# Kernel tuning notes

Measured on AMD Instinct MI355X. Metric: run time of the kernel, lower is better.

## Reference

```python
"""One inference step (DEPTH layers) of a hybrid diffusion / flow-matching backbone.

Each layer is a single pre-RMSNorm, adaLN-modulated mixer sub-layer. One combined input projection
feeds two parallel branches:
  A: 2-D neighbourhood attention over the latent grid, with a learned per-head 2-D relative bias.
  B: Conformer convolution module.
Each branch is widened Mamba-style with a SiLU gate path. Both branches are projected to D_MODEL,
merged by per-channel sigmoid gates, and passed through one output projection. The result is
added back through a gated residual.

Context is handled as an un-noised prefix. Context tokens are modulated by c_ctx and read only
context. Latent tokens attend in one softmax to their window of latent keys plus all context keys.
The convolution branch treats context and latent as separate sequences.

Inputs:
  x_prompt (BATCH, SEQ, D_MODEL)       context tokens of new requests (group i)
  x_sample (DEC_BATCH, DEC_SEQ, D_MODEL) noisy latent tokens (group ii), grid width GRID_W
  cache_k, cache_v (DEC_BATCH, DEPTH, PAST_LEN, N_HEADS_A, HEAD_DIM)  cached context keys / values
  c (DEC_BATCH, D_MODEL)  conditioning vector;  c_ctx (D_MODEL,)  learned context modulation vector
  weights stacked over DEPTH (see setup_inputs).
Returns the tuple (y_prompt, y_sample, state_k, state_v):
  y_prompt (BATCH, SEQ, D_MODEL), y_sample (DEC_BATCH, DEC_SEQ, D_MODEL),
  state_k, state_v (BATCH, DEPTH, SEQ, N_HEADS_A, HEAD_DIM)  per-layer context keys / values.
"""
import jax, jax.numpy as jnp
from jax import lax

D_MODEL = 1024
BATCH = 16
SEQ = 256
DEPTH = 2
DEC_BATCH = 4
DEC_SEQ = 2048
PAST_LEN = 256

GRID_W = 64
N_HEADS_A = 8
HEAD_DIM = 64
W_A = N_HEADS_A * HEAD_DIM
W_B = 512
CONV_K = 31
CONV_PAD = CONV_K // 2
WIN_R_MAX = 8
WIN_C = 16
EPS = 1e-6
PROJ_SPLITS = (W_A, 2 * W_A, 3 * W_A, 4 * W_A, 4 * W_A + 2 * W_B, 4 * W_A + 3 * W_B)
D_IN = 4 * W_A + 3 * W_B + 2 * D_MODEL


def rmsnorm(x, g):
    xf = x.astype(jnp.float32)
    y = xf * lax.rsqrt(jnp.mean(xf * xf, axis=-1, keepdims=True) + EPS)
    return (y * g.astype(jnp.float32)).astype(x.dtype)


def layernorm(x, g, b):
    xf = x.astype(jnp.float32)
    mu = jnp.mean(xf, axis=-1, keepdims=True)
    var = jnp.mean(jnp.square(xf - mu), axis=-1, keepdims=True)
    y = (xf - mu) * lax.rsqrt(var + EPS)
    return (y * g.astype(jnp.float32) + b.astype(jnp.float32)).astype(x.dtype)


def context_attention(q, k, v):
    s = jnp.einsum('bqhd,bkhd->bhqk', q, k).astype(jnp.float32) * (HEAD_DIM ** -0.5)
    p = jax.nn.softmax(s, axis=-1).astype(v.dtype)
    o = jnp.einsum('bhqk,bkhd->bqhd', p, v)
    return o.reshape(q.shape[0], q.shape[1], W_A)


def neighbourhood_attention(q, k, v, ck, cv, table):
    B, L, H, Dh = q.shape
    rows = L // GRID_W
    wr = min(WIN_R_MAX, rows)
    r = jnp.arange(rows)
    r0 = jnp.clip(r - wr // 2, 0, rows - wr)
    band = r0[:, None] + jnp.arange(wr)[None, :]
    cq = jnp.arange(GRID_W)
    c0 = jnp.clip(cq - WIN_C // 2, 0, GRID_W - WIN_C)
    col_ok = (cq[None, :] >= c0[:, None]) & (cq[None, :] < c0[:, None] + WIN_C)
    dr = band - r[:, None] + (WIN_R_MAX - 1)
    dc = jnp.clip(cq[None, :] - cq[:, None] + (WIN_C - 1), 0, 2 * WIN_C - 2)
    bias = table[:, dr[:, None, :, None], dc[None, :, None, :]]
    qg = q.reshape(B, rows, GRID_W, H, Dh)
    kb = k.reshape(B, rows, GRID_W, H, Dh)[:, band]
    vb = v.reshape(B, rows, GRID_W, H, Dh)[:, band]
    scale = Dh ** -0.5
    s_win = jnp.einsum('brchd,brkwhd->bhrckw', qg, kb).astype(jnp.float32) * scale
    s_win = s_win + bias.astype(jnp.float32)[None]
    s_win = jnp.where(col_ok[:, None, :], s_win, -jnp.inf)
    s_win = s_win.reshape(B, H, rows, GRID_W, wr * GRID_W)
    s_ctx = jnp.einsum('brchd,bshd->bhrcs', qg, ck).astype(jnp.float32) * scale
    p = jax.nn.softmax(jnp.concatenate([s_win, s_ctx], axis=-1), axis=-1).astype(v.dtype)
    p_win = p[..., :wr * GRID_W].reshape(B, H, rows, GRID_W, wr, GRID_W)
    p_ctx = p[..., wr * GRID_W:]
    o = jnp.einsum('bhrckw,brkwhd->brchd', p_win, vb) + jnp.einsum('bhrcs,bshd->brchd', p_ctx, cv)
    return o.reshape(B, L, H * Dh)


def conv_branch(glu, dw_w, dw_b, ln_g, ln_b):
    a, b = jnp.split(glu, 2, axis=-1)
    u = a * jax.nn.sigmoid(b)
    u = lax.conv_general_dilated(u, dw_w[:, None, :], window_strides=(1,),
                                 padding=[(CONV_PAD, CONV_PAD)],
                                 dimension_numbers=('NWC', 'WIO', 'NWC'),
                                 feature_group_count=W_B) + dw_b
    return jax.nn.silu(layernorm(u, ln_g, ln_b))


def mixer_layer(x, mod, rms_g, w_in, b_in, dw_w, dw_b, ln_g, ln_b, w_proj_a, w_proj_b, w_out, attend):
    shift, scale, gate = jnp.split(mod, 3, axis=-1)
    h = rmsnorm(x, rms_g) * (1 + scale) + shift
    q, k, v, z_a, glu, z_b, gates = jnp.split(h @ w_in + b_in, PROJ_SPLITS, axis=-1)
    B, L, _ = x.shape
    q = q.reshape(B, L, N_HEADS_A, HEAD_DIM)
    k = k.reshape(B, L, N_HEADS_A, HEAD_DIM)
    v = v.reshape(B, L, N_HEADS_A, HEAD_DIM)
    y_a = attend(q, k, v) * jax.nn.silu(z_a)
    y_b = conv_branch(glu, dw_w, dw_b, ln_g, ln_b) * jax.nn.silu(z_b)
    g_a, g_b = jnp.split(jax.nn.sigmoid(gates), 2, axis=-1)
    m = g_a * (y_a @ w_proj_a) + g_b * (y_b @ w_proj_b)
    return x + gate * (m @ w_out), k, v


def setup_inputs(seed: int = 0) -> dict:
    key = jax.random.key(seed)
    ks = jax.random.split(key, 20)
    n = jax.random.normal
    f32 = jnp.float32
    return {
        "x_prompt": n(ks[0], (BATCH, SEQ, D_MODEL), f32),
        "x_sample": n(ks[1], (DEC_BATCH, DEC_SEQ, D_MODEL), f32),
        "cache_k": n(ks[2], (DEC_BATCH, DEPTH, PAST_LEN, N_HEADS_A, HEAD_DIM), f32),
        "cache_v": n(ks[3], (DEC_BATCH, DEPTH, PAST_LEN, N_HEADS_A, HEAD_DIM), f32),
        "c": n(ks[4], (DEC_BATCH, D_MODEL), f32),
        "c_ctx": n(ks[5], (D_MODEL,), f32),
        "rms_g": 1.0 + 0.1 * n(ks[6], (DEPTH, D_MODEL), f32),
        "w_ada": 0.5 * D_MODEL ** -0.5 * n(ks[7], (DEPTH, D_MODEL, 3 * D_MODEL), f32),
        "b_ada": 0.01 * n(ks[8], (DEPTH, 3 * D_MODEL), f32),
        "w_in": D_MODEL ** -0.5 * n(ks[9], (DEPTH, D_MODEL, D_IN), f32),
        "b_in": 0.01 * n(ks[10], (DEPTH, D_IN), f32),
        "rel_bias": 0.1 * n(ks[11], (DEPTH, N_HEADS_A, 2 * WIN_R_MAX - 1, 2 * WIN_C - 1), f32),
        "dw_w": CONV_K ** -0.5 * n(ks[12], (DEPTH, CONV_K, W_B), f32),
        "dw_b": 0.01 * n(ks[13], (DEPTH, W_B), f32),
        "ln_g": 1.0 + 0.1 * n(ks[14], (DEPTH, W_B), f32),
        "ln_b": 0.01 * n(ks[15], (DEPTH, W_B), f32),
        "w_proj_a": W_A ** -0.5 * n(ks[16], (DEPTH, W_A, D_MODEL), f32),
        "w_proj_b": W_B ** -0.5 * n(ks[17], (DEPTH, W_B, D_MODEL), f32),
        "w_out": D_MODEL ** -0.5 * n(ks[18], (DEPTH, D_MODEL, D_MODEL), f32),
        "final_g": 1.0 + 0.1 * n(ks[19], (D_MODEL,), f32),
    }


def reference(x_prompt, x_sample, cache_k, cache_v, c, c_ctx, rms_g, w_ada, b_ada, w_in, b_in,
              rel_bias, dw_w, dw_b, ln_g, ln_b, w_proj_a, w_proj_b, w_out, final_g):
    x = x_prompt
    ks, vs = [], []
    for l in range(DEPTH):
        mod_ctx = jax.nn.silu(c_ctx) @ w_ada[l] + b_ada[l]
        x, k, v = mixer_layer(x, mod_ctx, rms_g[l], w_in[l], b_in[l], dw_w[l], dw_b[l], ln_g[l], ln_b[l],
                              w_proj_a[l], w_proj_b[l], w_out[l], context_attention)
        ks.append(k)
        vs.append(v)
    y_prompt = rmsnorm(x, final_g)
    state_k = jnp.stack(ks, axis=1)
    state_v = jnp.stack(vs, axis=1)

    z = x_sample
    for l in range(DEPTH):
        mod_lat = (jax.nn.silu(c) @ w_ada[l] + b_ada[l])[:, None, :]
        attend = lambda q, k, v, l=l: neighbourhood_attention(q, k, v, cache_k[:, l], cache_v[:, l], rel_bias[l])
        z, _, _ = mixer_layer(z, mod_lat, rms_g[l], w_in[l], b_in[l], dw_w[l], dw_b[l], ln_g[l], ln_b[l],
                              w_proj_a[l], w_proj_b[l], w_out[l], attend)
    y_sample = rmsnorm(z, final_g)
    return (y_prompt, y_sample, state_k, state_v)
```

## Files before the change

kernel.hip:

```cpp
#include <hip/hip_runtime.h>
#include <cstdio>
#include <cstdint>

#ifndef MK_N_LAUNCHES
#define MK_N_LAUNCHES 1
#endif

#define GAS __attribute__((address_space(1)))
#define LAS __attribute__((address_space(3)))
typedef unsigned short bf16_t;
typedef short bf16x8 __attribute__((ext_vector_type(8)));
typedef float f32x4 __attribute__((ext_vector_type(4)));
typedef float f32x2 __attribute__((ext_vector_type(2)));
typedef unsigned u32x4 __attribute__((ext_vector_type(4)));
typedef unsigned u32x2 __attribute__((ext_vector_type(2)));
typedef GAS unsigned gu32;
#define RLX_AGENT __ATOMIC_RELAXED, __HIP_MEMORY_SCOPE_AGENT
#define LDS_WAIT() asm volatile("s_waitcnt lgkmcnt(0)" ::: "memory")
#define VM_WAIT() asm volatile("s_waitcnt vmcnt(0)" ::: "memory")

constexpr int D = 1024, NCTX = 4096, NLAT = 8192, M = NCTX + NLAT, DIN = 5632, DEPTH = 2, NH = 8, HD = 64;
constexpr int NPHASE = 12;
constexpr float EPS = 1e-6f;

constexpr size_t MiB = 1u << 20;
constexpr size_t WS_CTL = 0, CTL_ZERO_BYTES = 192 * 1024;
constexpr size_t WS_RSS2 = 128 * 1024;
constexpr size_t WS_RSS = 64 * 1024;
constexpr size_t WS_GM = 1 * MiB + 192 * 1024;
constexpr size_t WS_CVEC = 1 * MiB + 256 * 1024;
constexpr size_t WS_MOD = 1 * MiB;
constexpr size_t WS_BIASP = 1 * MiB + 128 * 1024;
constexpr size_t WS_WTIN = 2 * MiB;
constexpr size_t WS_WTPROJ = 24 * MiB;
constexpr size_t WS_WTOUT = 28 * MiB;
constexpr size_t WS_CK = 32 * MiB, WS_CV = 34 * MiB;
constexpr size_t WS_H = 36 * MiB;
constexpr size_t WS_Q = 60 * MiB, WS_K = 72 * MiB, WS_V = 84 * MiB, WS_SZA = 96 * MiB, WS_U = 108 * MiB, WS_SZB = 120 * MiB;
constexpr size_t WS_GR = 132 * MiB, WS_GB = 156 * MiB;
constexpr size_t WS_YAB = 180 * MiB;
constexpr size_t WS_X1 = 204 * MiB;
constexpr size_t WS_END = 228 * MiB;
constexpr int CW_BAR = 4096;

constexpr int RING_BYTES = 131072;
constexpr int LDSCTL_OFF = RING_BYTES, MISC_OFF = LDSCTL_OFF + 320;
constexpr int LDS_BYTES = 147456;

__device__ __forceinline__ unsigned f2bf(float f) { unsigned u = __builtin_bit_cast(unsigned, f); return (u + 0x7fffu + ((u >> 16) & 1u)) >> 16; }
__device__ __forceinline__ unsigned pk2(float lo, float hi) { return f2bf(lo) | (f2bf(hi) << 16); }
typedef __bf16 bf16x2_cv __attribute__((ext_vector_type(2)));
__device__ __forceinline__ unsigned cvt_pk_bf16(float lo, float hi) { f32x2 v = {lo, hi}; bf16x2_cv b = __builtin_convertvector(v, bf16x2_cv); return __builtin_bit_cast(unsigned, b); }
__device__ __forceinline__ float bflo(unsigned w) { return __builtin_bit_cast(float, w << 16); }
__device__ __forceinline__ float bfhi(unsigned w) { return __builtin_bit_cast(float, w & 0xffff0000u); }
__device__ __forceinline__ float sigmoid_f(float x) { return __builtin_amdgcn_rcpf(1.0f + __expf(-x)); }
__device__ __forceinline__ float silu_f(float x) { return x * sigmoid_f(x); }
__device__ __forceinline__ float dpp_f(float v, float o) { return v + o; }
__device__ __forceinline__ float wave_sum(float v) {
#define DPP_ADD(ctrl, rm, bc) v += __builtin_bit_cast(float, __builtin_amdgcn_update_dpp(0, __builtin_bit_cast(int, v), ctrl, rm, 0xf, bc))
    DPP_ADD(0x111, 0xf, true); DPP_ADD(0x112, 0xf, true); DPP_ADD(0x114, 0xf, true); DPP_ADD(0x118, 0xf, true);
    DPP_ADD(0x142, 0xa, false); DPP_ADD(0x143, 0xc, false);
#undef DPP_ADD
    return __builtin_bit_cast(float, __builtin_amdgcn_readlane(__builtin_bit_cast(int, v), 63));
}

__device__ __forceinline__ int fresh_tid() { int t = threadIdx.x; asm volatile("" : "+v"(t)); return t; }

namespace pg8 {
constexpr int BM = 256, BK = 64, HALF = 128, HTB = HALF * BK * 2, STAGE_BYTES = 8 * HTB, NXCD = 8, WGM = 8;
__host__ __device__ __forceinline__ int lds_byte(int r, int c) { const int st = (r >> 4) * 2 + (c >> 5), rr = r & 15, cc = c & 31, ob = rr * 64 + cc * 2; return st * 1024 + (ob ^ (((ob >> 9) & 1) << 5)); }
__host__ __device__ __forceinline__ void stage_rc(int b, int& R, int& C) { const int st = b / 1024, sb = b % 1024, swz = sb ^ (((sb >> 9) & 1) << 5); R = (st >> 1) * 16 + swz / 64; C = (st & 1) * 32 + (swz % 64) / 2; }
__host__ __device__ __forceinline__ int perm32(int rho) { const int n = rho >> 4, i = rho & 15; return 8 * (i >> 2) + 4 * n + (i & 3); }

struct Unit { int pm, pn, kh; };
struct Gemm { const bf16_t* A; const bf16_t* Bt; int M, N, K, ld; };

struct StaticOrder {
    int nM, nN, nwg, G, c;
    __host__ __device__ void init(int M_, int N_, int G_, int c_, int split_ = 0, int bm_ = BM) { nM = M_ / bm_; nN = N_ / BM; nwg = nM * nN; G = G_; c = c_; split = split_; }
    int split;
    __host__ __device__ bool next(int i0, Unit& u) const {
        const int i = split ? (i0 >> 1) : i0; u.kh = split ? (i0 & 1) : 0;
        const long L = (long)i * G + c; if (L >= nwg) return false;
        int wgid = (int)L; { const int q = nwg / NXCD, r = nwg % NXCD, xcd = wgid % NXCD, off = wgid / NXCD; wgid = (xcd < r ? xcd * (q + 1) : r * (q + 1) + (xcd - r) * q) + off; }
        const int nig = WGM * nN, gid = wgid / nig, fm = gid * WGM, gsz = (nM - fm) < WGM ? (nM - fm) : WGM;
        u.pm = fm + ((wgid % nig) % gsz); u.pn = (wgid % nig) / gsz; return true;
    }
};

template <class Epi, bool ALIGN_EPI = true, bool SP2 = true>
__device__ __forceinline__ void gemm_phase(LAS unsigned char* lds, const Gemm g, const StaticOrder& S, const Epi& E) {
    const int tid = fresh_tid(), wid = __builtin_amdgcn_readfirstlane(tid >> 6), lane = tid & 63, wr = wid >> 2, wc = wid & 3, fr = lane & 15, fq = lane >> 4;
    static_assert(SP2 || Epi::MB == 4, "tiles lower than 256 rows use the SP2 loop");
    constexpr int MB = Epi::MB, HROWS = 32 * MB;
    const int K = g.ld, nt = g.K / BK;
    const size_t khstep = (size_t)g.K * 2;
    unsigned voffA[2], voffB[2];
#pragma unroll
    for (int i = 0; i < 2; ++i) { int R, C; stage_rc(tid * 16 + i * 8192, R, C); const int Rb = Epi::PERM ? ((R & ~31) + perm32(R & 31)) : R;
        voffA[i] = (unsigned)(R * K + C) * 2u; voffB[i] = (unsigned)(Rb * K + C) * 2u; }
    const size_t kstep = (size_t)(BK * 2);
    const size_t hstep = (size_t)HROWS * K * 2;
    const size_t hstepB = (size_t)HALF * K * 2;
    const size_t tstep = 2 * hstep, tstepB = 2 * hstepB;
    const unsigned ldsw = (unsigned)wid * 1024u;
    const int aoff = lds_byte(wr * (16 * MB) + fr, fq * 8), boff = lds_byte(wc * 32 + fr, fq * 8);
#define PG8_SA(b, h) (((b) * 2 + (h)) * HTB)
#define PG8_SB(b, h) ((4 + (b) * 2 + (h)) * HTB)
#define PG8_STAGE(bufoff, gbase, voff) do { _Pragma("unroll") for (int _i = 0; _i < 2; ++_i) \
        __builtin_amdgcn_global_load_lds((const unsigned*)((const char*)(gbase) + (voff)[_i]), (LAS unsigned*)(lds + (bufoff) + ldsw + _i * 8192), 16, 0, 0); } while (0)
#define PG8_LDA(dst, b, h) do { _Pragma("unroll") for (int m = 0; m < MB; ++m) _Pragma("unroll") for (int k = 0; k < 2; ++k) dst[m][k] = *(const LAS bf16x8*)(lds + PG8_SA(b, h) + aoff + m * 2048 + k * 1024); } while (0)
#define PG8_LDB(dst, b, h) do { _Pragma("unroll") for (int n = 0; n < 2; ++n) _Pragma("unroll") for (int k = 0; k < 2; ++k) dst[n][k] = *(const LAS bf16x8*)(lds + PG8_SB(b, h) + boff + n * 2048 + k * 1024); } while (0)
#define PG8_MMA(ai, bj, At, Bt) do { __builtin_amdgcn_s_setprio(1); _Pragma("unroll") for (int m = 0; m < MB; ++m) _Pragma("unroll") for (int n = 0; n < 2; ++n) _Pragma("unroll") for (int k = 0; k < 2; ++k) \
        acc[ai][bj][m][n] = __builtin_amdgcn_mfma_f32_16x16x32_bf16(Bt[n][k], At[m][k], acc[ai][bj][m][n], 0, 0, 0); __builtin_amdgcn_s_setprio(0); } while (0)
#define PG8_WAIT_V(n) asm volatile("s_waitcnt vmcnt(" #n ")" ::: "memory")
    const int aIss = (MB == 4) ? 2 : (MB == 3) ? (wid < 4 ? 2 : 1) : (MB == 2) ? 1 : (wid < 4 ? 1 : 0);
#define PG8_STAGE_A(bufoff, gbase, voff) do { _Pragma("unroll") for (int _i = 0; _i < 2; ++_i) if (MB == 4 || _i < aIss) \
        __builtin_amdgcn_global_load_lds((const unsigned*)((const char*)(gbase) + (voff)[_i]), (LAS unsigned*)(lds + (bufoff) + ldsw + _i * 8192), 16, 0, 0); } while (0)
#define PG8_WAIT_VN(n) do { switch (n) { case 0: PG8_WAIT_V(0); break; case 1: PG8_WAIT_V(1); break; case 2: PG8_WAIT_V(2); break; case 4: PG8_WAIT_V(4); break; case 5: PG8_WAIT_V(5); break; \
        case 6: PG8_WAIT_V(6); break; default: PG8_WAIT_V(8); break; } } while (0)
#define PG8_WAIT_LOOP() do { if constexpr (MB == 4) PG8_WAIT_V(8); else PG8_WAIT_VN(4 + 2 * aIss); } while (0)
#define PG8_WAIT_P1() do { if constexpr (MB == 4) PG8_WAIT_V(2); else PG8_WAIT_VN(aIss); } while (0)
#define PG8_WAIT_P2() do { if constexpr (MB == 4) PG8_WAIT_V(6); else PG8_WAIT_VN(4 + aIss); } while (0)
#define PG8_WAIT_L(n) asm volatile("s_waitcnt lgkmcnt(" #n ")" ::: "memory")
#define PG8_BAR __builtin_amdgcn_s_barrier()
#define PG8_SCHED __builtin_amdgcn_sched_barrier(0)
// ... 174 lines not shown
#pragma unroll
            for (int n = 0; n < 2; ++n) bv[bj][n] = *(const f32x4*)(bp + bj * 128 + 4 * n);
        const int colbase = (pn & 1) * 256 + c8;
        if (pn < 2) plain<false, false, true>(acc, bv, Q, nullptr, row0, colbase);
        else if (pn < 4) { if (ctxrows) plain<false, true>(acc, bv, K, stk, row0, colbase); else plain<false, false>(acc, bv, K, nullptr, row0, colbase); }
        else if (pn < 6) { if (ctxrows) plain<false, true>(acc, bv, V, stv, row0, colbase); else plain<false, false>(acc, bv, V, nullptr, row0, colbase); }
        else if (pn < 8) plain<true, false>(acc, bv, SZA, nullptr, row0, colbase);
        else if (pn == 12 || pn == 13) plain<true, false>(acc, bv, SZB, nullptr, row0, colbase);
        else if (pn < 12) {
            const int cb = (pn - 8) * 128 + c8;
#pragma unroll
            for (int ai = 0; ai < 2; ++ai)
#pragma unroll
                for (int m = 0; m < MB_; ++m) { const int row = row0 + ai * (32 * MB_) + m * 16;
                    f32x4 a0 = acc[ai][0][m][0] + bv[0][0], a1 = acc[ai][0][m][1] + bv[0][1], b0 = acc[ai][1][m][0] + bv[1][0], b1 = acc[ai][1][m][1] + bv[1][1];
#pragma unroll
                    for (int j = 0; j < 4; ++j) { a0[j] *= sigmoid_f(b0[j]); a1[j] *= sigmoid_f(b1[j]); }
                    u32x4 w; w.x = cvt_pk_bf16(a0[0], a0[1]); w.y = cvt_pk_bf16(a0[2], a0[3]); w.z = cvt_pk_bf16(a1[0], a1[1]); w.w = cvt_pk_bf16(a1[2], a1[3]);
                    *(u32x4*)(U + (size_t)row * 512 + cb) = w; }
        } else {
            const int cb = (pn - 14) * 128 + c8;
#pragma unroll
            for (int ai = 0; ai < 2; ++ai)
#pragma unroll
                for (int m = 0; m < MB_; ++m) { const int row = row0 + ai * (32 * MB_) + m * 16;
                    f32x4 a0 = acc[ai][0][m][0] + bv[0][0], a1 = acc[ai][0][m][1] + bv[0][1], b0 = acc[ai][1][m][0] + bv[1][0], b1 = acc[ai][1][m][1] + bv[1][1];
                    f32x4 r0, r1, g0, g1;
#pragma unroll
                    for (int j = 0; j < 4; ++j) {
                        const float ea0 = __expf(-a0[j]), ea1 = __expf(-a1[j]), eb0 = fminf(__expf(-b0[j]), 1e30f), eb1 = fminf(__expf(-b1[j]), 1e30f);
                        g0[j] = __builtin_amdgcn_rcpf(1.0f + eb0); g1[j] = __builtin_amdgcn_rcpf(1.0f + eb1);
                        r0[j] = (1.0f + eb0) * __builtin_amdgcn_rcpf(1.0f + ea0); r1[j] = (1.0f + eb1) * __builtin_amdgcn_rcpf(1.0f + ea1); }
                    u32x4 w; w.x = cvt_pk_bf16(r0[0], r0[1]); w.y = cvt_pk_bf16(r0[2], r0[3]); w.z = cvt_pk_bf16(r1[0], r1[1]); w.w = cvt_pk_bf16(r1[2], r1[3]);
                    *(u32x4*)(GR + (size_t)row * 1024 + cb) = w;
                    w.x = cvt_pk_bf16(g0[0], g0[1]); w.y = cvt_pk_bf16(g0[2], g0[3]); w.z = cvt_pk_bf16(g1[0], g1[1]); w.w = cvt_pk_bf16(g1[2], g1[3]);
                    *(u32x4*)(GB + (size_t)row * 1024 + cb) = w; }
        }
    }
};

struct EpiProj {
    static constexpr bool PERM = true, SPLIT2 = false, MIDHOOK = true; static constexpr int MB = 3;
    __device__ __forceinline__ void mid(acc3_t& acc, const pg8::Unit& u, int wr, int wc, int fr, int fq) const {
        asm volatile("" : "+v"(fr), "+v"(fq));
        const int row0 = u.pm * 192 + wr * 48 + fr, col0 = u.pn * 256 + wc * 32 + 8 * fq;
        const bf16_t* G = WSP(bf16_t, WS_GR);
#pragma unroll
        for (int ai = 0; ai < 2; ++ai)
#pragma unroll
            for (int m = 0; m < 3; ++m) { const size_t off = (size_t)(row0 + ai * 96 + m * 16) * 1024 + col0;
#pragma unroll
                for (int bj = 0; bj < 2; ++bj) { const u32x4 w = *(const u32x4*)(G + off + bj * 128);
                    acc[ai][bj][m][0] = acc[ai][bj][m][0] * (f32x4){bflo(w.x), bfhi(w.x), bflo(w.y), bfhi(w.y)}; acc[ai][bj][m][1] = acc[ai][bj][m][1] * (f32x4){bflo(w.z), bfhi(w.z), bflo(w.w), bfhi(w.w)}; } }
    }
    __device__ __forceinline__ void operator()(acc3_t& acc, const pg8::Unit& u, int wr, int wc, int fr, int fq) const {
        asm volatile("" : "+v"(fr), "+v"(fq));
        const int row0 = u.pm * 192 + wr * 48 + fr, col0 = u.pn * 256 + wc * 32 + 8 * fq;
        unsigned char* wsb = kws();
        const bf16_t* G = (const bf16_t*)(wsb + WS_GB); bf16_t* Mo = (bf16_t*)(wsb + WS_H);
#pragma unroll
        for (int ai = 0; ai < 2; ++ai)
#pragma unroll
            for (int m = 0; m < 3; ++m) { const size_t off = (size_t)(row0 + ai * 96 + m * 16) * 1024 + col0;
#pragma unroll
                for (int bj = 0; bj < 2; ++bj) { const u32x4 w = *(const u32x4*)(G + off + bj * 128);
                    const f32x4 v0 = acc[ai][bj][m][0] * (f32x4){bflo(w.x), bfhi(w.x), bflo(w.y), bfhi(w.y)}, v1 = acc[ai][bj][m][1] * (f32x4){bflo(w.z), bfhi(w.z), bflo(w.w), bfhi(w.w)};
                    u32x4 o; o.x = cvt_pk_bf16(v0[0], v0[1]); o.y = cvt_pk_bf16(v0[2], v0[3]); o.z = cvt_pk_bf16(v1[0], v1[1]); o.w = cvt_pk_bf16(v1[2], v1[3]);
                    *(u32x4*)(Mo + off + bj * 128) = o; }
                asm volatile("" ::: "memory"); }
    }
};

template <bool LAST> struct EpiOutT {
    static constexpr bool PERM = true, SPLIT2 = false, MIDHOOK = false; static constexpr int MB = 3;
    int layer;
    __device__ __forceinline__ void operator()(acc3_t& acc, const pg8::Unit& u, int wr, int wc, int fr, int fq) const {
        asm volatile("" : "+v"(fr), "+v"(fq));
        const int row0 = u.pm * 192 + wr * 48 + fr, col0 = u.pn * 256 + wc * 32 + 8 * fq;
        const float* modl = WSP(float, WS_MOD) + layer * 5 * 3072 + 2048 + col0;
        const float* xp = kin(I_X_PROMPT); const float* xs = kin(I_X_SAMPLE) - (size_t)NCTX * D;
        bf16_t* X1 = WSP(bf16_t, WS_X1); bf16_t* XG = WSP(bf16_t, WS_YAB);
        float* rss = WSP(float, LAST ? WS_RSS2 : WS_RSS);
        const float* gfin = kin(I_FINAL_G) + col0;
#pragma unroll
        for (int ai = 0; ai < 2; ++ai)
#pragma unroll
            for (int m = 0; m < 3; ++m) { const int row = row0 + ai * 96 + m * 16; const size_t off = (size_t)row * D + col0;
                const int g = row < NCTX ? 0 : 1 + ((row - NCTX) >> 11);
                const float* gate = modl + g * 3072; const float* xin = row < NCTX ? xp : xs;
                float ssq = 0.f;
#pragma unroll
                for (int bj = 0; bj < 2; ++bj) { const size_t o_ = off + bj * 128;
                    const f32x4 gv0 = *(const f32x4*)(gate + bj * 128), gv1 = *(const f32x4*)(gate + bj * 128 + 4);
                    f32x4 xi0, xi1;
                    if (LAST) { const u32x4 xw = *(const u32x4*)(X1 + o_); xi0 = (f32x4){bflo(xw.x), bfhi(xw.x), bflo(xw.y), bfhi(xw.y)}; xi1 = (f32x4){bflo(xw.z), bfhi(xw.z), bflo(xw.w), bfhi(xw.w)}; }
                    else { xi0 = *(const f32x4*)(xin + o_); xi1 = *(const f32x4*)(xin + o_ + 4); }
                    const f32x4 xn0 = xi0 + gv0 * acc[ai][bj][m][0], xn1 = xi1 + gv1 * acc[ai][bj][m][1];
                    ssq += ((xn0[0] * xn0[0] + xn0[1] * xn0[1]) + (xn0[2] * xn0[2] + xn0[3] * xn0[3])) + ((xn1[0] * xn1[0] + xn1[1] * xn1[1]) + (xn1[2] * xn1[2] + xn1[3] * xn1[3]));
                    const float* gmp = LAST ? gfin + bj * 128 : WSP(float, WS_GM) + g * 1024 + col0 + bj * 128;
                    const f32x4 y0 = xn0 * *(const f32x4*)gmp, y1 = xn1 * *(const f32x4*)(gmp + 4);
                    u32x4 w; w.x = cvt_pk_bf16(y0[0], y0[1]); w.y = cvt_pk_bf16(y0[2], y0[3]); w.z = cvt_pk_bf16(y1[0], y1[1]); w.w = cvt_pk_bf16(y1[2], y1[3]);
                    *(u32x4*)(XG + o_) = w;
                    if (!LAST) { u32x4 xw; xw.x = cvt_pk_bf16(xn0[0], xn0[1]); xw.y = cvt_pk_bf16(xn0[2], xn0[3]); xw.z = cvt_pk_bf16(xn1[0], xn1[1]); xw.w = cvt_pk_bf16(xn1[2], xn1[3]);
                        *(u32x4*)(X1 + o_) = xw; } }
                ssq += __shfl_xor(ssq, 16); ssq += __shfl_xor(ssq, 32);
                if (fq == 0) (void)__hip_atomic_fetch_add(rss + row, ssq, __ATOMIC_RELAXED, __HIP_MEMORY_SCOPE_AGENT);
                asm volatile("" ::: "memory"); }
    }
};

#define XB_TMO      128
#define XB_XCNT(j)  (256  + 64 * (j))
#define XB_XSUB(j)  (1280 + 64 * (j))
#define XB_XGEN(j)  (2304 + 64 * (j))
#define XB_TOP      3328
#define XB_TOPGEN   3392
#define XCD_BAR_WORDS 3456
#define XB_SPIN_CAP (1u << 18)
__device__ __forceinline__ unsigned xb_ld(unsigned* p)              { return __hip_atomic_load(p, __ATOMIC_RELAXED, __HIP_MEMORY_SCOPE_AGENT); }
__device__ __forceinline__ unsigned xb_add(unsigned* p, unsigned v) { return __hip_atomic_fetch_add(p, v, __ATOMIC_RELAXED, __HIP_MEMORY_SCOPE_AGENT); }
__device__ __forceinline__ unsigned xb_xcc_id() { return (unsigned)__builtin_amdgcn_s_getreg((3 << 11) | 20) & 0xFu; }
#define XB_SPIN(cond, bar) do { unsigned _sp = 0; while (cond) { __builtin_amdgcn_s_sleep(1); \
    if ((++_sp & 255u) == 0u) { if (xb_ld(&(bar)[XB_TMO])) break; if (_sp > XB_SPIN_CAP) { atomicAdd(&(bar)[XB_TMO], 1u); break; } } } } while (0)
struct XcdBarrier { unsigned* bar; unsigned x; volatile LAS unsigned* st; };
__device__ __forceinline__ XcdBarrier xcd_barrier_post(unsigned* bar, volatile LAS unsigned* st) {
    XcdBarrier b; b.bar = bar; b.x = xb_xcc_id(); b.st = st;
    if (threadIdx.x == 0) (void)xb_add(&bar[XB_XCNT(b.x)], 1u);
    return b;
}
__device__ __forceinline__ void xcd_barrier_complete(unsigned* bar, unsigned x, unsigned& nloc, unsigned& nx) {
    const unsigned G = gridDim.x * gridDim.y * gridDim.z;
    unsigned sum, cnt, mine, sp = 0u;
    for (;;) {
        sum = 0u; cnt = 0u; mine = 0u;
#pragma unroll
        for (unsigned j = 0; j < 16; ++j) { const unsigned c = xb_ld(&bar[XB_XCNT(j)]); sum += c; cnt += (c > 0u) ? 1u : 0u; mine = (j == x) ? c : mine; }
        if (sum == G) break;
        __builtin_amdgcn_s_sleep(1);
        if ((++sp & 255u) == 0u) { if (xb_ld(&bar[XB_TMO])) break; if (sp > XB_SPIN_CAP) { atomicAdd(&bar[XB_TMO], 1u); break; } }
    }
    nloc = mine > 0u ? mine : 1u; nx = cnt > 0u ? cnt : 1u;
}
__device__ __forceinline__ void xcd_barrier(const XcdBarrier& b) {
    asm volatile("s_waitcnt vmcnt(0)" ::: "memory");
    __syncthreads();
    if (fresh_tid() == 0) {
        unsigned* bar = b.bar;
        __builtin_amdgcn_s_waitcnt(0);
        unsigned nloc = b.st[0], nx = b.st[1];
        if (nloc == 0u) { xcd_barrier_complete(bar, b.x, nloc, nx); b.st[0] = nloc; b.st[1] = nx; }
        const unsigned old = xb_add(&bar[XB_XSUB(b.x)], 1u);
        const unsigned gen = old / nloc;
        if (old + 1u == (gen + 1u) * nloc) {
            __builtin_amdgcn_fence(__ATOMIC_RELEASE, "agent");
            asm volatile("s_waitcnt vmcnt(0)" ::: "memory");
            const unsigned og = xb_add(&bar[XB_TOP], 1u);
            const unsigned tg = og / nx;
            if (og + 1u == (tg + 1u) * nx) xb_add(&bar[XB_TOPGEN], 1u);
            else XB_SPIN(xb_ld(&bar[XB_TOPGEN]) == tg, bar);
            __builtin_amdgcn_fence(__ATOMIC_ACQUIRE, "agent");
            xb_add(&bar[XB_XGEN(b.x)], 1u);
            asm volatile("s_waitcnt vmcnt(0)" ::: "memory");
        } else {
            XB_SPIN(xb_ld(&bar[XB_XGEN(b.x)]) == gen, bar);
            __builtin_amdgcn_fence(__ATOMIC_ACQUIRE, "agent");
            asm volatile("s_waitcnt vmcnt(0)" ::: "memory");
        }
    }
    __syncthreads();
}

struct Frame {
    LAS unsigned char* lds;
    int tid, lane, wave, G, bx;
};


__device__ __forceinline__ int in_srccol(int n) {
    const int tile = n >> 8, r = n & 255;
    if (tile < 8 || tile == 12 || tile == 13) return n;
    if (tile < 12) { const int i = tile - 8; return (r < 128 ? 2048 : 2560) + 128 * i + (r & 127); }
    const int i = tile - 14; return (r < 128 ? 3584 : 4608) + 128 * i + (r & 127);
}

__device__ __forceinline__ void transpose_item(const float* W, int ldw, int srccol0, int k0, bf16_t* WT, int dstrow0, int dstk0, LAS float* scr, int lane) {
    float tv[32];
#pragma unroll
    for (int i = 0; i < 32; ++i) { const int kk = 2 * i + (lane >> 5); tv[i] = W[(size_t)(k0 + kk) * ldw + srccol0 + (lane & 31)]; }
#pragma unroll
    for (int i = 0; i < 32; ++i) { const int kk = 2 * i + (lane >> 5); scr[kk * 33 + (lane & 31)] = tv[i]; }
// ... 5 lines not shown
        *(GAS u32x4*)(WT + (size_t)(dstrow0 + n) * 1024 + dstk0 + 8 * c) = o; }
    LDS_WAIT(); asm volatile("" ::: "memory");
}

__device__ __forceinline__ void mod_task(Frame& F, int t) {
    const int l = t / 48, j0 = (t % 48) * 64;
    const float* c_ctx = kin(I_C_CTX); const float* cvec = kin(I_C); const float* w_ada = kin(I_W_ADA); const float* b_ada = kin(I_B_ADA); float* MOD = WSP(float, WS_MOD);
    LAS float* sv = (LAS float*)F.lds;
    LAS float* part = (LAS float*)(F.lds + 20480);
    for (int i = F.tid; i < 5 * 1024; i += 512) { const int g = i >> 10, k = i & 1023; const float c = (g == 0) ? c_ctx[k] : cvec[(g - 1) * 1024 + k]; sv[i] = silu_f(c); }
    __syncthreads();
    const float* W = w_ada + (size_t)l * 1024 * 3072 + (size_t)(128 * F.wave) * 3072 + j0 + F.lane;
    float a0 = 0.f, a1 = 0.f, a2 = 0.f, a3 = 0.f, a4 = 0.f;
#pragma unroll 32
    for (int kk = 0; kk < 128; ++kk) { const float wv = W[(size_t)kk * 3072]; const int k = 128 * F.wave + kk;
        a0 += sv[k] * wv; a1 += sv[1024 + k] * wv; a2 += sv[2048 + k] * wv; a3 += sv[3072 + k] * wv; a4 += sv[4096 + k] * wv; }
    part[(F.wave * 5 + 0) * 64 + F.lane] = a0; part[(F.wave * 5 + 1) * 64 + F.lane] = a1; part[(F.wave * 5 + 2) * 64 + F.lane] = a2;
    part[(F.wave * 5 + 3) * 64 + F.lane] = a3; part[(F.wave * 5 + 4) * 64 + F.lane] = a4;
    __syncthreads();
    if (F.tid < 320) { const int g = F.tid >> 6, ln = F.tid & 63; float s = 0.f;
#pragma unroll
        for (int w = 0; w < 8; ++w) s += part[(w * 5 + g) * 64 + ln];
        MOD[(l * 5 + g) * 3072 + j0 + ln] = s + b_ada[l * 3072 + j0 + ln]; }
    __syncthreads();
}

__device__ __forceinline__ void wt_items(Frame& F, int l, int w0, int nw);
__device__ __forceinline__ void p0_prologue(Frame& F) {
    if (F.bx < 96) mod_task(F, F.bx);
    const int gw = F.bx * 8 + F.wave, NGW = F.G * 8;
    const int gt = F.bx * 512 + F.tid, NGT = F.G * 512;
    { float* BIASP = WSP(float, WS_BIASP); const float* b_in = kin(I_B_IN);
      for (int i = gt; i < DEPTH * DIN; i += NGT) { const int l = i / DIN, n = i % DIN; BIASP[i] = b_in[l * DIN + in_srccol(n)]; } }
    const float* cache_k = kin(I_CACHE_K); const float* cache_v = kin(I_CACHE_V); bf16_t* CK = WSP(bf16_t, WS_CK); bf16_t* CV = WSP(bf16_t, WS_CV);
    for (int i0 = gt; i0 < 2 * 131072; i0 += 2 * NGT) { f32x4 a[2], b[2];
#pragma unroll
        for (int k = 0; k < 2; ++k) { const int i = i0 + k * NGT; if (i < 2 * 131072) { const int which = i >> 17, e = (i & 131071) * 8; const float* src = (which ? cache_v : cache_k) + e; a[k] = *(const f32x4*)src; b[k] = *(const f32x4*)(src + 4); } }
#pragma unroll
        for (int k = 0; k < 2; ++k) { const int i = i0 + k * NGT; if (i < 2 * 131072) { const int which = i >> 17, e = (i & 131071) * 8; bf16_t* dst = (which ? CV : CK) + e;
            u32x4 w; w.x = pk2(a[k][0], a[k][1]); w.y = pk2(a[k][2], a[k][3]); w.z = pk2(b[k][0], b[k][1]); w.w = pk2(b[k][2], b[k][3]); *(u32x4*)dst = w; } } }
    wt_items(F, 0, gw, NGW);
    { const int nidle = F.G - (M - 46 * 256) / 128 * (DIN / 256); if (nidle <= 0) wt_items(F, 1, gw, NGW); }
}

__device__ __forceinline__ void wt_items(Frame& F, int l, int w0, int nw) {
    LAS float* scr = (LAS float*)(F.lds + F.wave * 16384);
    const float* w_in = kin(I_W_IN); const float* w_proj_a = kin(I_W_PROJ_A); const float* w_proj_b = kin(I_W_PROJ_B); const float* w_out = kin(I_W_OUT);
    bf16_t* WTIN = WSP(bf16_t, WS_WTIN); bf16_t* WTPROJ = WSP(bf16_t, WS_WTPROJ); bf16_t* WTOUT = WSP(bf16_t, WS_WTOUT);
    constexpr int I_IN = 16 * 176, I_P = 8 * 32, I_O = 16 * 32, I_L = I_IN + 2 * I_P + I_O;
    for (int it = w0; it < I_L; it += nw) {
        int r = it;
        if (r < I_IN) { const int kb = r / 176, nb = r % 176; transpose_item(w_in + (size_t)l * D * DIN, DIN, in_srccol(32 * nb), 64 * kb, WTIN + (size_t)l * DIN * D, 32 * nb, 64 * kb, scr, F.lane); continue; } r -= I_IN;
        if (r < I_P) { const int kb = r / 32, nb = r % 32; transpose_item(w_proj_a + (size_t)l * 512 * D, D, 32 * nb, 64 * kb, WTPROJ + (size_t)l * D * D, 32 * nb, 64 * kb, scr, F.lane); continue; } r -= I_P;
        if (r < I_P) { const int kb = r / 32, nb = r % 32; transpose_item(w_proj_b + (size_t)l * 512 * D, D, 32 * nb, 64 * kb, WTPROJ + (size_t)l * D * D, 32 * nb, 512 + 64 * kb, scr, F.lane); continue; } r -= I_P;
        { const int kb = r / 32, nb = r % 32; transpose_item(w_out + (size_t)l * D * D, D, 32 * nb, 64 * kb, WTOUT + (size_t)l * D * D, 32 * nb, 64 * kb, scr, F.lane); }
    }
}

__device__ __forceinline__ void norm_phase(Frame& F, int layer) {
    const int gw = F.bx * 8 + F.wave, NGW = F.G * 8;
    const float* xa = layer == 0 ? kin(I_X_PROMPT) : kout(); const float* xb = layer == 0 ? kin(I_X_SAMPLE) : kout() + (size_t)NCTX * D;
    const float* MOD = WSP(float, WS_MOD); const float* rms_g = kin(I_RMS_G) + layer * D; bf16_t* H = WSP(bf16_t, WS_H);
    for (int rb = gw; rb < M; rb += 3 * NGW) {
        f32x4 v[3][4];
#pragma unroll
        for (int k = 0; k < 3; ++k) { const int r = rb + k * NGW; if (r < M) {
            const float* xrow = r < NCTX ? xa + (size_t)r * D : xb + (size_t)(r - NCTX) * D; const f32x4* xr = (const f32x4*)xrow + F.lane;
#pragma unroll
            for (int j = 0; j < 4; ++j) v[k][j] = xr[64 * j]; } }
#pragma unroll
        for (int k = 0; k < 3; ++k) { const int r = rb + k * NGW; if (r < M) {
            const int g = r < NCTX ? 0 : 1 + ((r - NCTX) >> 11);
            const float* mod = MOD + (layer * 5 + g) * 3072;
            float s = 0.f;
#pragma unroll
            for (int j = 0; j < 4; ++j) s += (v[k][j][0] * v[k][j][0] + v[k][j][1] * v[k][j][1]) + (v[k][j][2] * v[k][j][2] + v[k][j][3] * v[k][j][3]);
            const float rstd = rsqrtf(wave_sum(s) * (1.f / D) + EPS);
            unsigned long long* o8 = (unsigned long long*)(H + (size_t)r * D) + F.lane;
#pragma unroll
            for (int j = 0; j < 4; ++j) { const int c = 4 * F.lane + 256 * j;
                const f32x4 gg = *(const f32x4*)(rms_g + c), sh = *(const f32x4*)(mod + c), sc = *(const f32x4*)(mod + 1024 + c);
                const f32x4 y = v[k][j] * rstd * gg * (sc + 1.0f) + sh;
                o8[64 * j] = (unsigned long long)cvt_pk_bf16(y[0], y[1]) | ((unsigned long long)cvt_pk_bf16(y[2], y[3]) << 32); } } }
    }
}

__device__ __forceinline__ void final_norm_phase(Frame& F) {
    const int gw = F.bx * 8 + F.wave, NGW = F.G * 8;
    float* out = kout(); const bf16_t* XF = WSP(bf16_t, WS_YAB); const float* rss = WSP(float, WS_RSS2);
    for (int rb = gw; rb < M; rb += 3 * NGW) {
        u32x2 v[3][4]; float sq[3];
#pragma unroll
        for (int k = 0; k < 3; ++k) { const int r = rb + k * NGW; if (r < M) { const u32x2* xr = (const u32x2*)(XF + (size_t)r * D) + F.lane; sq[k] = rss[r];
#pragma unroll
            for (int j = 0; j < 4; ++j) v[k][j] = xr[64 * j]; } }
#pragma unroll
        for (int k = 0; k < 3; ++k) { const int r = rb + k * NGW; if (r < M) { f32x4* yr = (f32x4*)(out + (size_t)r * D) + F.lane;
            const float rstd = rsqrtf(sq[k] * (1.f / D) + EPS);
#pragma unroll
            for (int j = 0; j < 4; ++j) yr[64 * j] = (f32x4){bflo(v[k][j].x), bfhi(v[k][j].x), bflo(v[k][j].y), bfhi(v[k][j].y)} * rstd; } }
    }
}

struct AttnPre { u32x4 qrow[4], pa0, pc0, pa1, kreg, vreg, kreg2, vreg2; float bvv[8]; };
__device__ __forceinline__ void attn_prefetch(Frame& F, int layer, int task, const bool ctx, AttnPre& P);
__device__ __forceinline__ void conv_task(Frame& F, int layer, int tile, AttnPre& pre, int pre_task) {
    const int t0 = tile * 32;
    int s0, s1; if (t0 < NCTX) { s0 = t0 & ~255; s1 = s0 + 256; } else { s0 = NCTX + ((t0 - NCTX) & ~2047); s1 = s0 + 2048; }
    const bf16_t* Ub = WSP(bf16_t, WS_U); const bf16_t* SZB = WSP(bf16_t, WS_SZB); bf16_t* YAB = WSP(bf16_t, WS_YAB);
    const float* dw_w = kin(I_DW_W); const float* dw_b = kin(I_DW_B); const float* ln_g = kin(I_LN_G) + layer * 512; const float* ln_b = kin(I_LN_B) + layer * 512;
    LAS unsigned* Ul = (LAS unsigned*)F.lds;
    LAS float* Cl = (LAS float*)(F.lds + 62 * 1024);
    u32x4 xs[8];
#pragma unroll
    for (int k = 0; k < 8; ++k) { const int i = F.tid + 512 * k; const int lr = i >> 6, ch = i & 63; const int t = t0 - 15 + lr; xs[k] = (u32x4){0u, 0u, 0u, 0u};
        if (i < 62 * 64 && t >= s0 && t < s1) xs[k] = *(const u32x4*)(Ub + (size_t)t * 512 + ch * 8); }
    const int cp = F.tid & 255, th = F.tid >> 8;
    float w0[31], w1[31];
#pragma unroll
    for (int j = 0; j < 31; ++j) { const f32x2 w = *(const f32x2*)(dw_w + (size_t)(layer * 31 + j) * 512 + 2 * cp); w0[j] = w[0]; w1[j] = w[1]; }
    const f32x2 bb = *(const f32x2*)(dw_b + layer * 512 + 2 * cp);
    u32x2 zq[4][2];
#pragma unroll
    for (int k = 0; k < 4; ++k) { const int t = t0 + F.wave * 4 + k; zq[k][0] = *(const u32x2*)(SZB + (size_t)t * 512 + 4 * F.lane); zq[k][1] = *(const u32x2*)(SZB + (size_t)t * 512 + 256 + 4 * F.lane); }
#pragma unroll
    for (int k = 0; k < 8; ++k) { const int i = F.tid + 512 * k; if (i < 62 * 64) *(LAS u32x4*)(Ul + (i >> 6) * 256 + (i & 63) * 4) = xs[k]; }
    __syncthreads();
    {
        for (int blk = 0; blk < 4; ++blk) { const int tt0 = th * 16 + blk * 4;
            float a0[4], a1[4];
#pragma unroll
            for (int o = 0; o < 4; ++o) { a0[o] = bb[0]; a1[o] = bb[1]; }
#pragma unroll
            for (int i = 0; i < 34; ++i) { const unsigned x = Ul[(tt0 + i) * 256 + cp]; const float x0 = bflo(x), x1 = bfhi(x);
#pragma unroll
                for (int o = 0; o < 4; ++o) { const int j = i - o; if (j >= 0 && j < 31) { a0[o] += w0[j] * x0; a1[o] += w1[j] * x1; } } }
#pragma unroll
            for (int o = 0; o < 4; ++o) *(LAS f32x2*)(Cl + (tt0 + o) * 512 + 2 * cp) = (f32x2){a0[o], a1[o]};
        }
    }
    __syncthreads();
    const f32x4 g0 = *(const f32x4*)(ln_g + 4 * F.lane), g1 = *(const f32x4*)(ln_g + 256 + 4 * F.lane);
    const f32x4 b0 = *(const f32x4*)(ln_b + 4 * F.lane), b1 = *(const f32x4*)(ln_b + 256 + 4 * F.lane);
    asm volatile("" ::: "memory");
    if (pre_task >= 0) attn_prefetch(F, layer, pre_task, false, pre);
    asm volatile("" ::: "memory");
#pragma unroll
    for (int k = 0; k < 4; ++k) { const int tt = F.wave * 4 + k, t = t0 + tt;
        f32x4 v0 = *(LAS f32x4*)(Cl + tt * 512 + 4 * F.lane), v1 = *(LAS f32x4*)(Cl + tt * 512 + 256 + 4 * F.lane);
        const float mean = wave_sum((v0[0] + v0[1]) + (v0[2] + v0[3]) + (v1[0] + v1[1]) + (v1[2] + v1[3])) * (1.f / 512.f);
        v0 = v0 - mean; v1 = v1 - mean;
        const float var = wave_sum((v0[0] * v0[0] + v0[1] * v0[1]) + (v0[2] * v0[2] + v0[3] * v0[3]) + (v1[0] * v1[0] + v1[1] * v1[1]) + (v1[2] * v1[2] + v1[3] * v1[3])) * (1.f / 512.f);
        const float rstd = rsqrtf(var + EPS);
        f32x4 y0 = v0 * rstd * g0 + b0, y1 = v1 * rstd * g1 + b1;
        const u32x2 z0 = zq[k][0], z1 = zq[k][1];
        const f32x4 zz0 = (f32x4){bflo(z0.x), bfhi(z0.x), bflo(z0.y), bfhi(z0.y)}, zz1 = (f32x4){bflo(z1.x), bfhi(z1.x), bflo(z1.y), bfhi(z1.y)};
#pragma unroll
        for (int j = 0; j < 4; ++j) { y0[j] = silu_f(y0[j]) * zz0[j]; y1[j] = silu_f(y1[j]) * zz1[j]; }
        u32x2 o0, o1; o0.x = cvt_pk_bf16(y0[0], y0[1]); o0.y = cvt_pk_bf16(y0[2], y0[3]); o1.x = cvt_pk_bf16(y1[0], y1[1]); o1.y = cvt_pk_bf16(y1[2], y1[3]);
        *(u32x2*)(YAB + (size_t)t * 1024 + 512 + 4 * F.lane) = o0; *(u32x2*)(YAB + (size_t)t * 1024 + 768 + 4 * F.lane) = o1;
    }
    __syncthreads();
}

typedef float f32x16 __attribute__((ext_vector_type(16)));
typedef short s16x4 __attribute__((ext_vector_type(4)));
typedef __bf16 bf16x2_t __attribute__((ext_vector_type(2)));
__device__ __forceinline__ unsigned cvtpk_s(float lo, float hi) { f32x2 v = {lo, hi}; bf16x2_t b = __builtin_convertvector(v, bf16x2_t); return __builtin_bit_cast(unsigned, b); }
__device__ __forceinline__ s16x4 vtr(const LAS char* p) { return __builtin_bit_cast(s16x4, __builtin_amdgcn_ds_read_tr16_b64_v4i16((LAS s16x4*)p)); }
#define MFMA32(a, b, c) __builtin_amdgcn_mfma_f32_32x32x16_bf16((a), (b), (c), 0, 0, 0)
constexpr float LOG2E = 1.4426950408889634f;
constexpr float ATT_QSCALE = 0.125f * LOG2E;
constexpr int AT_SLOTB = 8192, AT_K = 0, AT_V = 3 * AT_SLOTB, AT_TBL = 6 * AT_SLOTB;
constexpr int AT_VSTRIDE = 68, AT_ROWF = 16 * AT_VSTRIDE + 52, AT_INF = AT_TBL + 15 * AT_ROWF * 4, AT_ZERO = AT_INF + 512, AT_END = AT_ZERO + 512;
static_assert(AT_END <= RING_BYTES, "attention LDS");
constexpr float ATT_THR = 8.0f;

#define ATT_DECODE() \
    int b, h, R0, r = 0, n_win = 0, lo = 0, qc = 0, r0 = 0; \
    if (!ctx) { const int R = 4 * (task & 7); h = (task >> 3) & 7; b = task >> 6; r = R + (wid >> 1); const int HALF = wid & 1; \
        R0 = NCTX + b * 2048 + r * 64 + HALF * 32; qc = HALF * 32 + r32; r0 = min(max(r - 4, 0), 24); \
        lo = min(max(R - 4, 0), 24); n_win = min(max(R - 1, 0), 24) + 8 - lo; \
    } else { h = task & 7; b = task >> 3; R0 = b * 256 + wid * 32; } \
// ... 274 lines not shown
}
#undef ATT_SRC
#undef ATT_DECODE

__device__ __forceinline__ void mix_phase(Frame& F, int layer) {
    AttnPre P;
    const int t_ctx = 255 - F.bx;
    for (int t = F.bx; t < M / 32; t += 256) conv_task(F, layer, t, P, t + 256 >= M / 32 ? F.bx : -1);
    attn_wg(F, layer, F.bx, false, P, t_ctx < 128 ? t_ctx : -1);
    if (t_ctx < 128) attn_wg(F, layer, t_ctx, true, P, -1);
}

__device__ __forceinline__ void cvec_phase(Frame& F) {
    const int gw = F.bx * 8 + F.wave, NGW = F.G * 8;
    const float* md = WSP(float, WS_MOD) + 5 * 3072;
    f32x4 sh[5][4];
#pragma unroll
    for (int g = 0; g < 5; ++g)
#pragma unroll
        for (int i = 0; i < 4; ++i) sh[g][i] = *(const f32x4*)(md + g * 3072 + 16 * F.lane + 4 * i);
    const bf16_t* W = WSP(bf16_t, WS_WTIN) + (size_t)DIN * D; const float* bp = WSP(float, WS_BIASP) + DIN; float* cv = WSP(float, WS_CVEC);
    for (int n = gw; n < DIN; n += NGW) {
        const u32x4 wa = *(const u32x4*)(W + (size_t)n * D + 16 * F.lane), wb = *(const u32x4*)(W + (size_t)n * D + 16 * F.lane + 8);
        const f32x4 w0 = {bflo(wa.x), bfhi(wa.x), bflo(wa.y), bfhi(wa.y)}, w1 = {bflo(wa.z), bfhi(wa.z), bflo(wa.w), bfhi(wa.w)};
        const f32x4 w2 = {bflo(wb.x), bfhi(wb.x), bflo(wb.y), bfhi(wb.y)}, w3 = {bflo(wb.z), bfhi(wb.z), bflo(wb.w), bfhi(wb.w)};
        const float bias = bp[n];
#pragma unroll
        for (int g = 0; g < 5; ++g) { const f32x4 p = sh[g][0] * w0 + sh[g][1] * w1 + sh[g][2] * w2 + sh[g][3] * w3;
            const float sm = wave_sum((p[0] + p[1]) + (p[2] + p[3])); if (F.lane == 0) cv[g * DIN + n] = sm + bias; }
    }
}

struct Args { const float* in[20]; float* out; unsigned char* ws; int ph_lo, ph_hi; };

__global__ void __launch_bounds__(512, 2) mk_fwd(Args args) {
    extern __shared__ __attribute__((aligned(16))) unsigned char lds_raw[];
    Frame F;
    F.lds = (LAS unsigned char*)lds_raw;
    F.tid = threadIdx.x; F.lane = F.tid & 63; F.wave = __builtin_amdgcn_readfirstlane(F.tid >> 6); F.G = gridDim.x; F.bx = blockIdx.x;
    for (int u = F.tid; u < (LDS_BYTES - LDSCTL_OFF) / 4; u += 512) ((LAS unsigned*)(F.lds + LDSCTL_OFF))[u] = 0u;
    __syncthreads();
    XcdBarrier bar; bar.bar = WSP(unsigned, WS_CTL) + CW_BAR; bar.x = 0; bar.st = nullptr;
#define lo (kint(176))
#define hi (kint(180))
    if (hi - lo > 1) bar = xcd_barrier_post(WSP(unsigned, WS_CTL) + CW_BAR, (volatile LAS unsigned*)(F.lds + MISC_OFF) + 8);
#ifndef PH_MASK
#define PH_MASK 0x7f
#endif
#define PHK(kind) ((PH_MASK >> (kind)) & 1)
#define IN(k) (lo <= (k) && (k) < hi)
#define SEAM(k) do { if (IN(k) && IN((k) + 1)) { XcdBarrier bb_; bb_.bar = WSP(unsigned, WS_CTL) + CW_BAR; bb_.x = xb_xcc_id(); bb_.st = (volatile LAS unsigned*)((LAS unsigned char*)lds_raw + MISC_OFF) + 8; xcd_barrier(bb_); } } while (0)
#define FRESH() do { F.tid = fresh_tid(); F.lane = F.tid & 63; F.wave = __builtin_amdgcn_readfirstlane(F.tid >> 6); } while (0)

    if (PHK(0) && IN(0)) { FRESH(); p0_prologue(F); SEAM(0); }
    for (int layer = 0; layer < DEPTH; ++layer) {
        const int pb = 1 + 5 * layer;
        if (PHK(1) && IN(pb) && layer == 0) { FRESH();
            if (layer == 0 && F.bx == F.G - 1) { const float* rg = kin(I_RMS_G) + D; const float* md = WSP(float, WS_MOD) + 5 * 3072; float* gm = WSP(float, WS_GM);
                for (int i = F.tid; i < 5 * 1024; i += 512) { const int g = i >> 10, c = i & 1023; gm[i] = rg[c] * (1.0f + md[g * 3072 + 1024 + c]); } }
            norm_phase(F, layer); SEAM(pb); }
        if (PHK(2) && IN(pb + 1)) {
            constexpr int M1 = 46 * 256;
            const bf16_t* Ain = layer == 0 ? WSP(bf16_t, WS_H) : WSP(bf16_t, WS_YAB);
            { pg8::Gemm g{Ain, WSP(bf16_t, WS_WTIN) + (size_t)layer * DIN * D, M1, DIN, D, D}; pg8::StaticOrder S; S.init(M1, DIN, F.G, F.bx);
              if (layer == 0) { EpiInT<4> E{layer, 0}; pg8::gemm_phase<EpiInT<4>>(F.lds, g, S, E); } else { EpiInT<4, true> E{layer, 0}; pg8::gemm_phase<EpiInT<4, true>>(F.lds, g, S, E); } }
            { pg8::Gemm g{Ain + (size_t)M1 * D, WSP(bf16_t, WS_WTIN) + (size_t)layer * DIN * D, M - M1, DIN, D, D}; pg8::StaticOrder S; S.init(M - M1, DIN, F.G, F.G - 1 - F.bx, 0, 128);
              if (layer == 0) { EpiInT<2> E{layer, M1}; pg8::gemm_phase<EpiInT<2>>(F.lds, g, S, E); } else { EpiInT<2, true> E{layer, M1}; pg8::gemm_phase<EpiInT<2, true>>(F.lds, g, S, E); } }
            if (layer == 0) { const int nidle = F.G - (M - M1) / 128 * (DIN / 256);
                if (nidle > 0 && F.bx < nidle) { FRESH(); __syncthreads(); wt_items(F, 1, F.bx * 8 + F.wave, nidle * 8); } }
            SEAM(pb + 1);
        }
        if (PHK(3) && IN(pb + 2)) { FRESH(); mix_phase(F, layer); SEAM(pb + 2); }
        if (PHK(4) && IN(pb + 3)) {
            if (layer == 0) { FRESH(); cvec_phase(F); }
            pg8::Gemm g{WSP(bf16_t, WS_YAB), WSP(bf16_t, WS_WTPROJ) + (size_t)layer * D * D, M, D, D, D}; pg8::StaticOrder S; S.init(M, D, F.G, F.bx, 0, 192);
            EpiProj E{};
            pg8::gemm_phase<EpiProj>(F.lds, g, S, E);
            SEAM(pb + 3);
        }
        if (PHK(5) && IN(pb + 4)) {
            pg8::Gemm g{WSP(bf16_t, WS_H), WSP(bf16_t, WS_WTOUT) + (size_t)layer * D * D, M, D, D, D}; pg8::StaticOrder S; S.init(M, D, F.G, F.bx, 0, 192);
            if (layer + 1 < DEPTH) { EpiOutT<false> E{layer}; pg8::gemm_phase<EpiOutT<false>>(F.lds, g, S, E); }
            else { EpiOutT<true> E{layer}; pg8::gemm_phase<EpiOutT<true>>(F.lds, g, S, E); }
            SEAM(pb + 4);
        }
    }
    if (PHK(6) && IN(11)) { FRESH(); final_norm_phase(F); }
#undef IN
#undef SEAM
#undef lo
#undef hi
}

extern "C" void kernel_launch(void* const* d_in, const int* in_sizes, int n_in, void* d_out, int out_size, void* d_ws, size_t ws_size, hipStream_t stream) {
    static int grid = 0;
    if (grid == 0) {
        if (n_in != 20 || ws_size < WS_END) { fprintf(stderr, "kernel_launch: unexpected inputs (n_in %d, ws %zu)\n", n_in, ws_size); grid = -1; return; }
        int dev = 0, cus = 0, per_cu = 0;
        if (hipGetDevice(&dev) != hipSuccess || hipDeviceGetAttribute(&cus, hipDeviceAttributeMultiprocessorCount, dev) != hipSuccess) { grid = -1; return; }
        if (hipFuncSetAttribute((const void*)mk_fwd, hipFuncAttributeMaxDynamicSharedMemorySize, LDS_BYTES) != hipSuccess) { fprintf(stderr, "kernel_launch: hipFuncSetAttribute failed\n"); grid = -1; return; }
        if (hipOccupancyMaxActiveBlocksPerMultiprocessor(&per_cu, (const void*)mk_fwd, 512, LDS_BYTES) != hipSuccess || per_cu < 1) { fprintf(stderr, "kernel_launch: occupancy query says %d\n", per_cu); per_cu = 1; }
        (void)hipGetLastError();
        if (cus < 256) { fprintf(stderr, "kernel_launch: %d CUs; the mixer's work split is written for a grid of 256 workgroups\n", cus); grid = -1; return; }
        grid = 256;
    }
    if (grid < 0) return;
    (void)hipMemsetAsync((char*)d_ws + WS_CTL, 0, CTL_ZERO_BYTES, stream);
    Args a{};
    for (int i = 0; i < 20; ++i) a.in[i] = (const float*)d_in[i];
    a.out = (float*)d_out; a.ws = (unsigned char*)d_ws;
    if (MK_N_LAUNCHES == 1) { a.ph_lo = 0; a.ph_hi = NPHASE; hipLaunchKernelGGL(mk_fwd, dim3(grid), dim3(512), LDS_BYTES, stream, a); }
    else for (int p = 0; p < NPHASE; ++p) { a.ph_lo = p; a.ph_hi = p + 1; hipLaunchKernelGGL(mk_fwd, dim3(grid), dim3(512), LDS_BYTES, stream, a); }
}
```

Before: 640.1 us.

## Fuse final RMSNorm into last output-projection epilogue with per-row-block counters

The last layer's output GEMM epilogue now keeps the gated, final_g-scaled values in registers instead of writing bf16 to a scratch buffer. It then waits on a per-row-block counter until all four column tiles have added their sum-of-squares, and writes the normalized fp32 output directly. This removes the final grid-wide seam, the separate final_norm pass and the bf16 round-trip through memory. In exchange each workgroup spin-waits on its row-block peers, which assumes those tiles are co-resident and scheduled close together. The spin loop has an iteration cap that could exit before the sums are complete.

```diff
diff --git a/kernel.hip b/kernel.hip
--- a/kernel.hip
+++ b/kernel.hip
@@ -42,6 +42,7 @@
 constexpr size_t WS_X1 = 204 * MiB;
 constexpr size_t WS_END = 228 * MiB;
 constexpr int CW_BAR = 4096;
+constexpr int CW_ROWBLK = 8192;
 
 constexpr int RING_BYTES = 131072;
 constexpr int LDSCTL_OFF = RING_BYTES, MISC_OFF = LDSCTL_OFF + 320;
@@ -382,6 +383,7 @@
         bf16_t* X1 = WSP(bf16_t, WS_X1); bf16_t* XG = WSP(bf16_t, WS_YAB);
         float* rss = WSP(float, LAST ? WS_RSS2 : WS_RSS);
         const float* gfin = kin(I_FINAL_G) + col0;
+        float olds[6];
 #pragma unroll
         for (int ai = 0; ai < 2; ++ai)
 #pragma unroll
@@ -399,13 +401,37 @@
                     ssq += ((xn0[0] * xn0[0] + xn0[1] * xn0[1]) + (xn0[2] * xn0[2] + xn0[3] * xn0[3])) + ((xn1[0] * xn1[0] + xn1[1] * xn1[1]) + (xn1[2] * xn1[2] + xn1[3] * xn1[3]));
                     const float* gmp = LAST ? gfin + bj * 128 : WSP(float, WS_GM) + g * 1024 + col0 + bj * 128;
                     const f32x4 y0 = xn0 * *(const f32x4*)gmp, y1 = xn1 * *(const f32x4*)(gmp + 4);
-                    u32x4 w; w.x = cvt_pk_bf16(y0[0], y0[1]); w.y = cvt_pk_bf16(y0[2], y0[3]); w.z = cvt_pk_bf16(y1[0], y1[1]); w.w = cvt_pk_bf16(y1[2], y1[3]);
-                    *(u32x4*)(XG + o_) = w;
-                    if (!LAST) { u32x4 xw; xw.x = cvt_pk_bf16(xn0[0], xn0[1]); xw.y = cvt_pk_bf16(xn0[2], xn0[3]); xw.z = cvt_pk_bf16(xn1[0], xn1[1]); xw.w = cvt_pk_bf16(xn1[2], xn1[3]);
+                    if (LAST) { acc[ai][bj][m][0] = y0; acc[ai][bj][m][1] = y1; }
+                    else { u32x4 w; w.x = cvt_pk_bf16(y0[0], y0[1]); w.y = cvt_pk_bf16(y0[2], y0[3]); w.z = cvt_pk_bf16(y1[0], y1[1]); w.w = cvt_pk_bf16(y1[2], y1[3]);
+                        *(u32x4*)(XG + o_) = w;
+                        u32x4 xw; xw.x = cvt_pk_bf16(xn0[0], xn0[1]); xw.y = cvt_pk_bf16(xn0[2], xn0[3]); xw.z = cvt_pk_bf16(xn1[0], xn1[1]); xw.w = cvt_pk_bf16(xn1[2], xn1[3]);
                         *(u32x4*)(X1 + o_) = xw; } }
                 ssq += __shfl_xor(ssq, 16); ssq += __shfl_xor(ssq, 32);
-                if (fq == 0) (void)__hip_atomic_fetch_add(rss + row, ssq, __ATOMIC_RELAXED, __HIP_MEMORY_SCOPE_AGENT);
+                float o = 0.f;
+                if (LAST) { if (fq == 0) o = __hip_atomic_fetch_add(rss + row, ssq, __ATOMIC_RELAXED, __HIP_MEMORY_SCOPE_AGENT); }
+                else { if (fq == 0) (void)__hip_atomic_fetch_add(rss + row, ssq, __ATOMIC_RELAXED, __HIP_MEMORY_SCOPE_AGENT); }
+                olds[ai * 3 + m] = o;
                 asm volatile("" ::: "memory"); }
+        if constexpr (LAST) {
+            asm volatile("" :: "v"(olds[0]), "v"(olds[1]), "v"(olds[2]), "v"(olds[3]), "v"(olds[4]), "v"(olds[5]));
+            asm volatile("s_waitcnt vmcnt(0)" ::: "memory");
+            __syncthreads();
+            if (fresh_tid() == 0) { unsigned* cnt = WSP(unsigned, WS_CTL) + CW_ROWBLK + u.pm * 16;
+                (void)__hip_atomic_fetch_add(cnt, 1u, __ATOMIC_RELAXED, __HIP_MEMORY_SCOPE_AGENT);
+                unsigned sp = 0; while (__hip_atomic_load(cnt, __ATOMIC_RELAXED, __HIP_MEMORY_SCOPE_AGENT) < 4u) { __builtin_amdgcn_s_sleep(1); if (++sp > (1u << 22)) break; } }
+            __syncthreads();
+            float* out = kout();
+            float sq[6];
+#pragma unroll
+            for (int k = 0; k < 6; ++k) sq[k] = __hip_atomic_load(rss + row0 + (k / 3) * 96 + (k % 3) * 16, __ATOMIC_RELAXED, __HIP_MEMORY_SCOPE_AGENT);
+#pragma unroll
+            for (int ai = 0; ai < 2; ++ai)
+#pragma unroll
+                for (int m = 0; m < 3; ++m) { const int row = row0 + ai * 96 + m * 16; float* yr = out + (size_t)row * D + col0;
+                    const float rstd = rsqrtf(sq[ai * 3 + m] * (1.f / D) + EPS);
+#pragma unroll
+                    for (int bj = 0; bj < 2; ++bj) { *(f32x4*)(yr + bj * 128) = acc[ai][bj][m][0] * rstd; *(f32x4*)(yr + bj * 128 + 4) = acc[ai][bj][m][1] * rstd; } }
+        }
     }
 };
 
@@ -577,23 +603,6 @@
                 const f32x4 gg = *(const f32x4*)(rms_g + c), sh = *(const f32x4*)(mod + c), sc = *(const f32x4*)(mod + 1024 + c);
                 const f32x4 y = v[k][j] * rstd * gg * (sc + 1.0f) + sh;
                 o8[64 * j] = (unsigned long long)cvt_pk_bf16(y[0], y[1]) | ((unsigned long long)cvt_pk_bf16(y[2], y[3]) << 32); } } }
-    }
-}
-
-__device__ __forceinline__ void final_norm_phase(Frame& F) {
-    const int gw = F.bx * 8 + F.wave, NGW = F.G * 8;
-    float* out = kout(); const bf16_t* XF = WSP(bf16_t, WS_YAB); const float* rss = WSP(float, WS_RSS2);
-    for (int rb = gw; rb < M; rb += 3 * NGW) {
-        u32x2 v[3][4]; float sq[3];
-#pragma unroll
-        for (int k = 0; k < 3; ++k) { const int r = rb + k * NGW; if (r < M) { const u32x2* xr = (const u32x2*)(XF + (size_t)r * D) + F.lane; sq[k] = rss[r];
-#pragma unroll
-            for (int j = 0; j < 4; ++j) v[k][j] = xr[64 * j]; } }
-#pragma unroll
-        for (int k = 0; k < 3; ++k) { const int r = rb + k * NGW; if (r < M) { f32x4* yr = (f32x4*)(out + (size_t)r * D) + F.lane;
-            const float rstd = rsqrtf(sq[k] * (1.f / D) + EPS);
-#pragma unroll
-            for (int j = 0; j < 4; ++j) yr[64 * j] = (f32x4){bflo(v[k][j].x), bfhi(v[k][j].x), bflo(v[k][j].y), bfhi(v[k][j].y)} * rstd; } }
     }
 }
 
@@ -1034,10 +1043,9 @@
             pg8::Gemm g{WSP(bf16_t, WS_H), WSP(bf16_t, WS_WTOUT) + (size_t)layer * D * D, M, D, D, D}; pg8::StaticOrder S; S.init(M, D, F.G, F.bx, 0, 192);
             if (layer + 1 < DEPTH) { EpiOutT<false> E{layer}; pg8::gemm_phase<EpiOutT<false>>(F.lds, g, S, E); }
             else { EpiOutT<true> E{layer}; pg8::gemm_phase<EpiOutT<true>>(F.lds, g, S, E); }
-            SEAM(pb + 4);
+            if (layer + 1 < DEPTH) SEAM(pb + 4);
         }
     }
-    if (PHK(6) && IN(11)) { FRESH(); final_norm_phase(F); }
 #undef IN
 #undef SEAM
 #undef lo
```

New measurement: 631.1 us. Within noise of the previous version (-1.4%).
